# Kernel tuning notes

Hardware: AMD Instinct MI355X
Metric: run time of the kernel (lower is better)

## Reference

```python
"""One hybrid decoder layer: parallel Mamba-2 SSD and stick-breaking attention branches merged by per-channel sigmoid gates (Griffin-style), followed by a causal ConvFFN.

Inputs : x (BATCH, SEQ, D_MODEL) float32 plus per-layer parameters stacked on a leading DEPTH axis.
Output : (BATCH, SEQ, D_MODEL).

Layer:
  u   = RMSNorm(x)
  P   = u @ w_in  -> [z | x_ssm, B, C | dt | q | k | v | gate logits]
  y1  = W_ssm_out( GroupRMSNorm( SSD(conv(x_ssm,B,C), dt) * silu(z) ) )
  y2  = W_att_out( StickBreaking(QKnorm(q), QKnorm(k), v) )
  x   = x + W_o( sigmoid(g1) * y1 + sigmoid(g2) * y2 )
  x   = x + W_down( silu(dwconv3(u2 W_a)) * (u2 W_b) ),  u2 = RMSNorm(x)
"""
import math
import jax, jax.numpy as jnp
from jax import lax
import numpy as np

D_MODEL = 2048
BATCH = 2
SEQ = 4096
DEPTH = 1

SSM_EXPAND = 2
D_INNER = SSM_EXPAND * D_MODEL
SSM_HEAD_DIM = 64
SSM_HEADS = D_INNER // SSM_HEAD_DIM
SSM_GROUPS = 8
SSM_HEADS_PER_GROUP = SSM_HEADS // SSM_GROUPS
SSM_STATE = 128
SSM_CONV = 4
SSM_CONV_DIM = D_INNER + 2 * SSM_GROUPS * SSM_STATE
CHUNK = 128
SB_HEADS = 16
SB_HEAD_DIM = 128
SB_WIDTH = SB_HEADS * SB_HEAD_DIM
Q_BLOCK = 128
N_BRANCHES = 2
FFN_DIM = 5632
FFN_CONV = 3
EPS = 1e-6

_SPLIT_SIZES = [D_INNER, SSM_CONV_DIM, SSM_HEADS, SB_WIDTH, SB_WIDTH, SB_WIDTH, N_BRANCHES * D_MODEL]
D_IN_PROJ = sum(_SPLIT_SIZES)
SPLIT_IDX = [int(v) for v in np.cumsum(_SPLIT_SIZES)[:-1]]


def rms_norm(x, w):
    xf = x.astype(jnp.float32)
    y = xf * lax.rsqrt(jnp.mean(xf * xf, axis=-1, keepdims=True) + EPS)
    return (y * w.astype(jnp.float32)).astype(x.dtype)


def causal_dwconv(x, w, b):
    K = w.shape[0]
    S = x.shape[1]
    xp = jnp.pad(x, ((0, 0), (K - 1, 0), (0, 0)))
    y = b
    for k in range(K):
        y = y + w[k] * xp[:, k:k + S, :]
    return y


def ssd_chunked(x, dt, a_neg, Bm, Cm):
    """Mamba-2 SSD, chunked form.
    x (b,l,h,p), dt (b,l,h), a_neg (h), Bm/Cm (b,l,g,n) -> y (b,l,h,p)."""
    b, l, h, p = x.shape
    G, E, N = SSM_GROUPS, SSM_HEADS_PER_GROUP, SSM_STATE
    nc = l // CHUNK
    dtype = x.dtype
    xc = x.reshape(b, nc, CHUNK, G, E, p)
    dtc = dt.reshape(b, nc, CHUNK, G, E)
    Bc = Bm.reshape(b, nc, CHUNK, G, N)
    Cc = Cm.reshape(b, nc, CHUNK, G, N)
    a = dtc.astype(jnp.float32) * a_neg.reshape(G, E).astype(jnp.float32)
    a = jnp.moveaxis(a, 2, -1)
    acs = jnp.cumsum(a, axis=-1)
    idx = jnp.arange(CHUNK)
    causal = idx[:, None] >= idx[None, :]
    seg = acs[..., :, None] - acs[..., None, :]
    Lmat = jnp.exp(jnp.where(causal, seg, -jnp.inf)).astype(dtype)
    xdt = xc * dtc[..., None]
    cb = jnp.einsum('bcqgn,bcsgn->bcgqs', Cc, Bc)
    y_diag = jnp.einsum('bcgqs,bcgeqs,bcsgep->bcqgep', cb, Lmat, xdt)
    decay_states = jnp.exp(acs[..., -1:] - acs).astype(dtype)
    states = jnp.einsum('bcsgn,bcges,bcsgep->bcgepn', Bc, decay_states, xdt)
    chunk_decay = jnp.exp(acs[..., -1]).astype(dtype)

    def step(hstate, inp):
        s_c, d_c = inp
        return hstate * d_c[..., None, None] + s_c, hstate

    h0 = jnp.zeros((b, G, E, p, N), dtype)
    _, prev = lax.scan(step, h0, (jnp.moveaxis(states, 1, 0), jnp.moveaxis(chunk_decay, 1, 0)))
    prev = jnp.moveaxis(prev, 0, 1)
    y_off = jnp.einsum('bcqgn,bcgepn,bcgeq->bcqgep', Cc, prev, jnp.exp(acs).astype(dtype))
    return (y_diag + y_off).reshape(b, l, h, p)


def stick_breaking_attention(q, k, v):
    """q,k,v (b,h,S,d). A[t,s] = sigmoid(z_ts) * prod_{s<j<t} (1 - sigmoid(z_tj)), s < t."""
    b, h, S, d = q.shape
    nb = S // Q_BLOCK
    scale = 1.0 / math.sqrt(d)
    key_pos = jnp.arange(S)

    def block(i):
        start = i * Q_BLOCK
        qb = lax.dynamic_slice_in_dim(q, start, Q_BLOCK, axis=2)
        z = jnp.einsum('bhqd,bhkd->bhqk', qb, k).astype(jnp.float32) * scale
        q_pos = start + jnp.arange(Q_BLOCK)
        mask = key_pos[None, :] < q_pos[:, None]
        log_beta = jax.nn.log_sigmoid(z)
        log_keep = jnp.where(mask, jax.nn.log_sigmoid(-z), 0.0)
        later = lax.cumsum(log_keep, axis=log_keep.ndim - 1, reverse=True) - log_keep
        att = jnp.where(mask, jnp.exp(log_beta + later), 0.0)
        return jnp.einsum('bhqk,bhkd->bhqd', att.astype(v.dtype), v)

    out = lax.map(block, jnp.arange(nb))
    return jnp.moveaxis(out, 0, 2).reshape(b, h, S, d)


def setup_inputs(seed: int = 0) -> dict:
    key = jax.random.key(seed)
    ks = jax.random.split(key, 24)
    f32 = jnp.float32
    L = DEPTH

    def nrm(k, shape, scale):
        return jax.random.normal(k, shape, f32) * scale

    x = jax.random.normal(ks[0], (BATCH, SEQ, D_MODEL), f32)
    norm1_w = 1.0 + nrm(ks[1], (L, D_MODEL), 0.01)
    w_in = nrm(ks[2], (L, D_MODEL, D_IN_PROJ), D_MODEL ** -0.5)
    conv_ssm_w = nrm(ks[3], (L, SSM_CONV, SSM_CONV_DIM), SSM_CONV ** -0.5)
    conv_ssm_b = nrm(ks[4], (L, SSM_CONV_DIM), 0.01)
    dt0 = jnp.exp(jax.random.uniform(ks[5], (L, SSM_HEADS), f32, math.log(1e-3), math.log(1e-1)))
    dt_bias = dt0 + jnp.log(-jnp.expm1(-dt0))
    a_log = jnp.log(jax.random.uniform(ks[6], (L, SSM_HEADS), f32, 1.0, 16.0))
    d_skip = 1.0 + nrm(ks[7], (L, SSM_HEADS), 0.01)
    ssm_norm_w = 1.0 + nrm(ks[8], (L, D_INNER), 0.01)
    q_norm_w = 1.0 + nrm(ks[9], (L, SB_HEAD_DIM), 0.01)
    k_norm_w = 1.0 + nrm(ks[10], (L, SB_HEAD_DIM), 0.01)
    gate_b = nrm(ks[11], (L, N_BRANCHES * D_MODEL), 0.01)
    w_ssm_out = nrm(ks[12], (L, D_INNER, D_MODEL), D_INNER ** -0.5)
    w_att_out = nrm(ks[13], (L, SB_WIDTH, D_MODEL), SB_WIDTH ** -0.5)
    w_o = nrm(ks[14], (L, D_MODEL, D_MODEL), D_MODEL ** -0.5)
    norm2_w = 1.0 + nrm(ks[15], (L, D_MODEL), 0.01)
    w_up = nrm(ks[16], (L, D_MODEL, 2 * FFN_DIM), D_MODEL ** -0.5)
    conv_ffn_w = nrm(ks[17], (L, FFN_CONV, FFN_DIM), FFN_CONV ** -0.5)
    conv_ffn_b = nrm(ks[18], (L, FFN_DIM), 0.01)
    w_down = nrm(ks[19], (L, FFN_DIM, D_MODEL), FFN_DIM ** -0.5)
    return {"x": x, "norm1_w": norm1_w, "w_in": w_in, "conv_ssm_w": conv_ssm_w,
            "conv_ssm_b": conv_ssm_b, "dt_bias": dt_bias, "a_log": a_log, "d_skip": d_skip,
            "ssm_norm_w": ssm_norm_w, "q_norm_w": q_norm_w, "k_norm_w": k_norm_w,
            "gate_b": gate_b, "w_ssm_out": w_ssm_out, "w_att_out": w_att_out, "w_o": w_o,
            "norm2_w": norm2_w, "w_up": w_up, "conv_ffn_w": conv_ffn_w,
            "conv_ffn_b": conv_ffn_b, "w_down": w_down}


def reference(x, norm1_w, w_in, conv_ssm_w, conv_ssm_b, dt_bias, a_log, d_skip,
              ssm_norm_w, q_norm_w, k_norm_w, gate_b, w_ssm_out, w_att_out, w_o,
              norm2_w, w_up, conv_ffn_w, conv_ffn_b, w_down):
    b, S, _ = x.shape
    for l in range(DEPTH):
        u = rms_norm(x, norm1_w[l])
        proj = u @ w_in[l]
        z, xbc, dt_raw, q, k, v, gate_logits = jnp.split(proj, SPLIT_IDX, axis=-1)

        xbc = jax.nn.silu(causal_dwconv(xbc, conv_ssm_w[l], conv_ssm_b[l]))
        xs, Bm, Cm = jnp.split(xbc, [D_INNER, D_INNER + SSM_GROUPS * SSM_STATE], axis=-1)
        dt = jax.nn.softplus(dt_raw + dt_bias[l])
        a_neg = -jnp.exp(a_log[l])
        xs_h = xs.reshape(b, S, SSM_HEADS, SSM_HEAD_DIM)
        y = ssd_chunked(xs_h, dt, a_neg,
                        Bm.reshape(b, S, SSM_GROUPS, SSM_STATE),
                        Cm.reshape(b, S, SSM_GROUPS, SSM_STATE))
        y = y + d_skip[l][:, None] * xs_h
        y = y.reshape(b, S, D_INNER) * jax.nn.silu(z)
        y = rms_norm(y.reshape(b, S, SSM_GROUPS, D_INNER // SSM_GROUPS),
                     ssm_norm_w[l].reshape(SSM_GROUPS, D_INNER // SSM_GROUPS)).reshape(b, S, D_INNER)
        y_ssm = y @ w_ssm_out[l]

        qh = rms_norm(q.reshape(b, S, SB_HEADS, SB_HEAD_DIM), q_norm_w[l]).transpose(0, 2, 1, 3)
        kh = rms_norm(k.reshape(b, S, SB_HEADS, SB_HEAD_DIM), k_norm_w[l]).transpose(0, 2, 1, 3)
        vh = v.reshape(b, S, SB_HEADS, SB_HEAD_DIM).transpose(0, 2, 1, 3)
        att = stick_breaking_attention(qh, kh, vh)
        y_att = att.transpose(0, 2, 1, 3).reshape(b, S, SB_WIDTH) @ w_att_out[l]

        gates = jax.nn.sigmoid(gate_logits + gate_b[l]).reshape(b, S, N_BRANCHES, D_MODEL)
        mixed = gates[:, :, 0, :] * y_ssm + gates[:, :, 1, :] * y_att
        x = x + mixed @ w_o[l]

        u2 = rms_norm(x, norm2_w[l])
        up = u2 @ w_up[l]
        a_in, g_in = jnp.split(up, [FFN_DIM], axis=-1)
        a_in = causal_dwconv(a_in, conv_ffn_w[l], conv_ffn_b[l])
        x = x + (jax.nn.silu(a_in) * g_in) @ w_down[l]
    return x
```

## Files before the change

### kernel.hip

```cpp
#include <hip/hip_runtime.h>
#include <hip/hip_cooperative_groups.h>
#include <cstdio>
#include <cstdint>
namespace cg = cooperative_groups;
#ifndef MK_N_LAUNCHES
#define MK_N_LAUNCHES 1
#endif
#include <hip/hip_runtime.h>
#include <cstdio>
#include <cstdint>
namespace pg8 {
#define PG8_LAS __attribute__((address_space(3)))
typedef unsigned short bf16_t;
typedef short bf16x8 __attribute__((ext_vector_type(8)));
typedef float f32x4 __attribute__((ext_vector_type(4)));
typedef unsigned u32x4 __attribute__((ext_vector_type(4)));
constexpr int BM = 256, BK = 64, HALF = 128, HTB = HALF * BK * 2  , STAGE_BYTES = 8 * HTB, NXCD = 8, WGM = 8;

__host__ __device__ __forceinline__ int lds_byte(int r, int c) { const int st = (r >> 4) * 2 + (c >> 5), rr = r & 15, cc = c & 31, ob = rr * 64 + cc * 2; return st * 1024 + (ob ^ (((ob >> 9) & 1) << 5)); }
__host__ __device__ __forceinline__ void stage_rc(int b, int& R, int& C) { const int st = b / 1024, sb = b % 1024, swz = sb ^ (((sb >> 9) & 1) << 5); R = (st >> 1) * 16 + swz / 64; C = (st & 1) * 32 + (swz % 64) / 2; }
__host__ __device__ __forceinline__ int perm32(int rho) { const int n = rho >> 4, i = rho & 15; return 8 * (i >> 2) + 4 * n + (i & 3); }

struct Unit { int pm, pn; };
struct Gemm { const bf16_t* A; const bf16_t* Bt; int M, N, K; };
// ... 193 lines not shown
typedef float f32x16 __attribute__((ext_vector_type(16)));
typedef unsigned u32x4 __attribute__((ext_vector_type(4)));
typedef LAS unsigned char* lptr;
constexpr int NTHR = 512, NWAVES = 8;
constexpr int BATCH = 2, SEQ = 4096, DM = 2048, MTOK = BATCH * SEQ;
constexpr int DIN = 4096, NPROJ = 20736;
constexpr int OFF_Z = 0, OFF_XBC = 4096, OFF_Q = 10240, OFF_K = 12288, OFF_V = 14336, OFF_G = 16384, OFF_DT = 20480;
constexpr int FFN = 5632, NUP = 2 * FFN;
constexpr float EPS = 1e-6f;
constexpr size_t MiB = 1u << 20;
constexpr size_t WS_CTL = 0, WS_WIN = 1 * MiB, WS_WSSM = 82 * MiB, WS_WATT = 98 * MiB, WS_WO = 106 * MiB, WS_WUP = 114 * MiB, WS_WDN = 158 * MiB,
                 WS_U = 180 * MiB, WS_Y = 212 * MiB, WS_PROJ = 276 * MiB, WS_END = 600 * MiB;
constexpr size_t WS_ST = WS_WIN  , WS_MIX = WS_WIN  , WS_UP = WS_PROJ  , WS_H = WS_PROJ + 176 * MiB  ;
constexpr size_t CTL_ROWSS = 0, CTL_CD = 65536, CTL_BAR = 131072, CTL_BAR_BYTES = 16384;
constexpr int LDS_BYTES = 150 * 1024;

DI unsigned pk2(float lo, float hi) { return pg8::cvt_pk_bf16(lo, hi); }
DI float bflo(unsigned w) { return __uint_as_float(w << 16); }
DI float bfhi(unsigned w) { return __uint_as_float(w & 0xffff0000u); }
DI float bf1(bf16_t h) { return __uint_as_float((unsigned)h << 16); }
DI float wave_sum(float v) {
#pragma unroll
    for (int o = 1; o < 64; o <<= 1) v += __shfl_xor(v, o);
    return v;
}
DI float siluf_(float v) { return v / (1.0f + __expf(-v)); }
DI float softplusf_(float v) { return fmaxf(v, 0.f) + log1pf(__expf(-fabsf(v))); }
#define MFMA32(a, b, c) __builtin_amdgcn_mfma_f32_32x32x16_bf16((a), (b), (c), 0, 0, 0)
DI int crow(int r, int hi) { return (r & 3) + 8 * (r >> 2) + 4 * hi; }
typedef short v4i16_t __attribute__((ext_vector_type(4)));
DI s16x4 trread(lptr p) { return __builtin_bit_cast(s16x4, __builtin_amdgcn_ds_read_tr16_b64_v4i16((LAS v4i16_t*)p)); }
DI bf16x8 trfrag(lptr plo, lptr phi) { const s16x4 a = trread(plo), b = trread(phi); return __builtin_shufflevector(a, b, 0, 1, 2, 3, 4, 5, 6, 7); }
DI int tr_off(int lane, int rs) { const int i = lane & 15; return (i >> 2) * rs + (((lane >> 4) & 1) * 16 + (i & 3) * 4) * 2; }

struct Args { const float* in[20]; float* out; unsigned char* ws; int ph_lo, ph_hi; };

DI void p0_transpose_item(const float* W, int K, int N, bf16_t* WT, LAS float* scr, int item, int lane, bool winmap) {
    const int nblk = N / 32, kb = item / nblk, nb = item % nblk, k0 = 64 * kb, n0 = 32 * nb;
    int d0 = n0;
    if (winmap) { if (n0 >= 10304) d0 = n0 - 64; else if (n0 >= 10240) d0 = OFF_DT + (n0 - 10240); }
#pragma unroll 8
    for (int i = 0; i < 32; ++i) { const int kk = 2 * i + (lane >> 5); scr[kk * 33 + (lane & 31)] = W[(size_t)(k0 + kk) * N + n0 + (lane & 31)]; }
    asm volatile("s_waitcnt lgkmcnt(0)" ::: "memory");
    const int c = lane & 7;
#pragma unroll
    for (int j = 0; j < 4; ++j) { const int n = (lane >> 3) + 8 * j; const LAS float* s = scr + (8 * c) * 33 + n;
        u32x4 o; o.x = pk2(s[0 * 33], s[1 * 33]); o.y = pk2(s[2 * 33], s[3 * 33]); o.z = pk2(s[4 * 33], s[5 * 33]); o.w = pk2(s[6 * 33], s[7 * 33]);
        *(u32x4*)(WT + (size_t)(d0 + n) * K + k0 + 8 * c) = o; }
    asm volatile("s_waitcnt lgkmcnt(0)" ::: "memory");
}
DI void p0_prologue(const Args& a, lptr lds, int vcu, int G) {
    const int tid = threadIdx.x, lane = tid & 63, wave = tid >> 6;
    unsigned char* ws = a.ws;
    LAS float* scr = (LAS float*)(lds + wave * 16384);
    const int gw = vcu * NWAVES + wave, NGW = G * NWAVES;
    const int gt = blockIdx.x * NTHR + tid, NGT = G * NTHR;
    for (int i = gt; i < MTOK; i += NGT) ((float*)(ws + WS_CTL + CTL_ROWSS))[i] = 0.f;
    { u32x4* p = (u32x4*)((bf16_t*)(ws + WS_WIN) + (size_t)20544 * DM); const int n16 = 192 * DM * 2 / 16; for (int i = gt; i < n16; i += NGT) p[i] = (u32x4){0u, 0u, 0u, 0u}; }
    constexpr int I_IN = (DM / 64) * (20544 / 32), I_SSM = (DIN / 64) * (DM / 32), I_ATT = (DM / 64) * (DM / 32), I_O = I_ATT, I_UP = (DM / 64) * (NUP / 32), I_DN = (FFN / 64) * (DM / 32);
    constexpr int NITEMS = I_IN + I_SSM + I_ATT + I_O + I_UP + I_DN;
    for (int it = gw; it < NITEMS; it += NGW) {
        int r = it;
        if (r < I_IN)  { p0_transpose_item(a.in[2], DM, 20544, (bf16_t*)(ws + WS_WIN), scr, r, lane, true); continue; } r -= I_IN;
        if (r < I_SSM) { p0_transpose_item(a.in[12], DIN, DM, (bf16_t*)(ws + WS_WSSM), scr, r, lane, false); continue; } r -= I_SSM;
        if (r < I_ATT) { p0_transpose_item(a.in[13], DM, DM, (bf16_t*)(ws + WS_WATT), scr, r, lane, false); continue; } r -= I_ATT;
        if (r < I_O)   { p0_transpose_item(a.in[14], DM, DM, (bf16_t*)(ws + WS_WO), scr, r, lane, false); continue; } r -= I_O;
        if (r < I_UP)  { p0_transpose_item(a.in[16], DM, NUP, (bf16_t*)(ws + WS_WUP), scr, r, lane, false); continue; } r -= I_UP;
        p0_transpose_item(a.in[19], FFN, DM, (bf16_t*)(ws + WS_WDN), scr, r, lane, false);
    }
    const float* x = a.in[0]; const float* nw = a.in[1]; bf16_t* U = (bf16_t*)(ws + WS_U);
    for (int m = gw; m < MTOK; m += NGW) {
        const f32x4* xr = (const f32x4*)(x + (size_t)m * DM) + lane;
        f32x4 v[8]; float s = 0.f;
#pragma unroll
        for (int j = 0; j < 8; ++j) { v[j] = xr[64 * j]; s += (v[j].x * v[j].x + v[j].y * v[j].y) + (v[j].z * v[j].z + v[j].w * v[j].w); }
        const float r = 1.0f / sqrtf(wave_sum(s) * (1.0f / DM) + EPS);
        unsigned long long* o8 = (unsigned long long*)(U + (size_t)m * DM) + lane;
#pragma unroll
        for (int j = 0; j < 8; ++j) { const f32x4 w = ((const f32x4*)nw)[64 * j + lane];
            o8[64 * j] = (unsigned long long)pk2(v[j].x * r * w.x, v[j].y * r * w.y) | ((unsigned long long)pk2(v[j].z * r * w.z, v[j].w * r * w.w) << 32); }
    }
}

DI void conv_item(const bf16_t* srow, int seq0, int col, const float* cw, const float* cb, int tg, lptr dst, int rs, int dbyte, const LAS float* scale) {
    const int ch = col - OFF_XBC;
    float w[4][8], bs[8], h0[8], h1[8], h2[8];
#pragma unroll
    for (int k = 0; k < 4; ++k) { const f32x4 a = *(const f32x4*)(cw + (size_t)k * 6144 + ch), b = *(const f32x4*)(cw + (size_t)k * 6144 + ch + 4);
        w[k][0] = a.x; w[k][1] = a.y; w[k][2] = a.z; w[k][3] = a.w; w[k][4] = b.x; w[k][5] = b.y; w[k][6] = b.z; w[k][7] = b.w; }
    { const f32x4 a = *(const f32x4*)(cb + ch), b = *(const f32x4*)(cb + ch + 4); bs[0] = a.x; bs[1] = a.y; bs[2] = a.z; bs[3] = a.w; bs[4] = b.x; bs[5] = b.y; bs[6] = b.z; bs[7] = b.w; }
    const int t0 = tg * 8;
    u32x4 raw[11];
#pragma unroll
    for (int i = 0; i < 11; ++i) { const int t = t0 - 3 + i; const bool ok = (seq0 + t) >= 0; raw[i] = *(const u32x4*)(srow + (ptrdiff_t)(ok ? t : 0) * NPROJ + col); if (!ok) raw[i] = (u32x4){0u, 0u, 0u, 0u}; }
#define CV_UNPACK(dstv, r_) do { dstv[0] = bflo(r_.x); dstv[1] = bfhi(r_.x); dstv[2] = bflo(r_.y); dstv[3] = bfhi(r_.y); dstv[4] = bflo(r_.z); dstv[5] = bfhi(r_.z); dstv[6] = bflo(r_.w); dstv[7] = bfhi(r_.w); } while (0)
    CV_UNPACK(h0, raw[0]); CV_UNPACK(h1, raw[1]); CV_UNPACK(h2, raw[2]);
#pragma unroll
    for (int tt = 0; tt < 8; ++tt) {
        float cur[8], y[8]; CV_UNPACK(cur, raw[3 + tt]);
        const float sc = scale ? scale[t0 + tt] : 1.0f;
#pragma unroll
        for (int j = 0; j < 8; ++j) { const float v = bs[j] + w[0][j] * h0[j] + w[1][j] * h1[j] + w[2][j] * h2[j] + w[3][j] * cur[j]; y[j] = siluf_(v) * sc; h0[j] = h1[j]; h1[j] = h2[j]; h2[j] = cur[j]; }
        u32x4 o; o.x = pk2(y[0], y[1]); o.y = pk2(y[2], y[3]); o.z = pk2(y[4], y[5]); o.w = pk2(y[6], y[7]);
        *(LAS u32x4*)(dst + (t0 + tt) * rs + dbyte) = o;
    }
#undef CV_UNPACK
}

DI void ssd_dt(const Args& a, const bf16_t* srow, int g, LAS float* dtv, LAS float* acs, float* cd_out) {
    const int lane = threadIdx.x & 63, e = threadIdx.x >> 6, head = g * 8 + e;
    const float bias = a.in[5][head], A = -__expf(a.in[6][head]);
    const float d0 = softplusf_(bf1(srow[(size_t)(2 * lane) * NPROJ + OFF_DT + head]) + bias), d1 = softplusf_(bf1(srow[(size_t)(2 * lane + 1) * NPROJ + OFF_DT + head]) + bias);
    const float a0 = d0 * A, a1 = d1 * A; float inc = a0 + a1;
#pragma unroll
    for (int o = 1; o < 64; o <<= 1) { const float t = __shfl_up(inc, o); if (lane >= o) inc += t; }
    dtv[e * 128 + 2 * lane] = d0; dtv[e * 128 + 2 * lane + 1] = d1;
    acs[e * 128 + 2 * lane] = inc - a1; acs[e * 128 + 2 * lane + 1] = inc;
    if (cd_out && lane == 63) cd_out[head] = __expf(inc);
}

DI void ssd_states_unit(const Args& a, lptr lds, int b, int c, int g) {
    int tid_ = threadIdx.x; asm volatile("" : "+v"(tid_));
    const int tid = tid_, lane = tid & 63, wid = __builtin_amdgcn_readfirstlane(tid >> 6), r32 = lane & 31, hi = lane >> 5;
    const bf16_t* proj = (const bf16_t*)(a.ws + WS_PROJ);
    const bf16_t* srow = proj + (size_t)(b * SEQ + c * 128) * NPROJ;
    const int seq0 = c * 128;
    constexpr int RSB = 288, RSX = 544;
    lptr Bn = lds, Xn = lds + 128 * RSB; LAS float* dtv = (LAS float*)(lds + 128 * RSB + 128 * RSX); LAS float* acs = dtv + 1024; LAS float* wsc = acs + 1024;
    float* cd = (float*)(a.ws + WS_CTL + CTL_CD) + (size_t)(b * 32 + c) * 64;
    ssd_dt(a, srow, g, dtv, acs, cd);
    __syncthreads();
    for (int i = tid; i < 1024; i += NTHR) { const int e = i >> 7; wsc[i] = dtv[i] * __expf(acs[e * 128 + 127] - acs[i]); }
    if (tid < 256) conv_item(srow, seq0, OFF_XBC + DIN + g * 128 + (tid & 15) * 8, a.in[3], a.in[4], tid >> 4, Bn, RSB, (tid & 15) * 16, nullptr);
    bf16_t* ST = (bf16_t*)(a.ws + WS_ST) + (size_t)((b * 32 + c) * 64 + g * 8) * 8192;
    const int tro_b = tr_off(lane, RSB), tro_x = tr_off(lane, RSX);
    for (int r = 0; r < 2; ++r) {
        __syncthreads();
        { const int cc = tid & 31, tg = tid >> 5, e = r * 4 + (cc >> 3);
          conv_item(srow, seq0, OFF_XBC + g * 512 + r * 256 + cc * 8, a.in[3], a.in[4], tg, Xn, RSX, cc * 16, wsc + e * 128); }
        __syncthreads();
        const int hl = wid >> 1, nh = wid & 1;
        f32x16 acc[2][2];
#pragma unroll
        for (int i = 0; i < 2; ++i)
#pragma unroll
            for (int j = 0; j < 2; ++j)
#pragma unroll
                for (int k = 0; k < 16; ++k) acc[i][j][k] = 0.f;
#pragma unroll 2
        for (int ks = 0; ks < 8; ++ks) {
            const int krow = 16 * ks + 8 * hi;
            bf16x8 af[2], bfr[2];
#pragma unroll
            for (int pb = 0; pb < 2; ++pb) { lptr p = Xn + krow * RSX + (hl * 64 + 32 * pb) * 2 + tro_x; af[pb] = trfrag(p, p + 4 * RSX); }
#pragma unroll
            for (int nb = 0; nb < 2; ++nb) { lptr p = Bn + krow * RSB + (64 * nh + 32 * nb) * 2 + tro_b; bfr[nb] = trfrag(p, p + 4 * RSB); }
#pragma unroll
            for (int pb = 0; pb < 2; ++pb)
#pragma unroll
                for (int nb = 0; nb < 2; ++nb) acc[pb][nb] = MFMA32(af[pb], bfr[nb], acc[pb][nb]);
        }
        bf16_t* dst = ST + (size_t)(r * 4 + hl) * 8192;
#pragma unroll
        for (int pb = 0; pb < 2; ++pb)
#pragma unroll
            for (int nb = 0; nb < 2; ++nb)
#pragma unroll
                for (int i = 0; i < 16; ++i) { const unsigned w = pk2(acc[pb][nb][i], 0.f); dst[(32 * pb + crow(i, hi)) * 128 + 64 * nh + 32 * nb + r32] = (bf16_t)(w & 0xffffu); }
    }
    __syncthreads();
}

DI void attn_unit(const Args& a, lptr lds, int b, int h, int qb) {
    int tid_ = threadIdx.x; asm volatile("" : "+v"(tid_));
    const int tid = tid_, lane = tid & 63, wid = __builtin_amdgcn_readfirstlane(tid >> 6), r32 = lane & 31, hi = lane >> 5;
    const bf16_t* proj = (const bf16_t*)(a.ws + WS_PROJ);
    bf16_t* att = (bf16_t*)(a.ws + WS_U);
    const size_t rowbase = (size_t)b * SEQ; const int q0 = qb * 256;
    constexpr int RSK = 272, RSV = 288;
    lptr Qs = lds, Ks = lds, Vs = lds + 64 * RSK;
    const int dc = tid & 15, rsub = tid >> 4;
    float wn[8];
    { const f32x4 w0 = *(const f32x4*)(a.in[9] + dc * 8), w1 = *(const f32x4*)(a.in[9] + dc * 8 + 4); const float sc = 0.08838834764831845f * 1.4426950408889634f;
      wn[0] = w0.x * sc; wn[1] = w0.y * sc; wn[2] = w0.z * sc; wn[3] = w0.w * sc; wn[4] = w1.x * sc; wn[5] = w1.y * sc; wn[6] = w1.z * sc; wn[7] = w1.w * sc; }
#pragma unroll 2
    for (int i = 0; i < 8; ++i) { const int row = rsub + 32 * i;
        const u32x4 r_ = *(const u32x4*)(proj + (rowbase + q0 + row) * NPROJ + OFF_Q + h * 128 + dc * 8);
        float f[8] = {bflo(r_.x), bfhi(r_.x), bflo(r_.y), bfhi(r_.y), bflo(r_.z), bfhi(r_.z), bflo(r_.w), bfhi(r_.w)};
        float ss = 0.f;
#pragma unroll
        for (int j = 0; j < 8; ++j) ss += f[j] * f[j];
        ss += __shfl_xor(ss, 1); ss += __shfl_xor(ss, 2); ss += __shfl_xor(ss, 4); ss += __shfl_xor(ss, 8);
        const float rn = 1.0f / sqrtf(ss * (1.0f / 128.0f) + EPS);
        u32x4 o; o.x = pk2(f[0] * rn * wn[0], f[1] * rn * wn[1]); o.y = pk2(f[2] * rn * wn[2], f[3] * rn * wn[3]); o.z = pk2(f[4] * rn * wn[4], f[5] * rn * wn[5]); o.w = pk2(f[6] * rn * wn[6], f[7] * rn * wn[7]);
        *(LAS u32x4*)(Qs + row * RSK + dc * 16) = o; }
    __syncthreads();
    bf16x8 qf[8];
#pragma unroll
    for (int ds = 0; ds < 8; ++ds) qf[ds] = *(const LAS bf16x8*)(Qs + (wid * 32 + r32) * RSK + (16 * ds + 8 * hi) * 2);
    __syncthreads();
    { const f32x4 w0 = *(const f32x4*)(a.in[10] + dc * 8), w1 = *(const f32x4*)(a.in[10] + dc * 8 + 4);
      wn[0] = w0.x; wn[1] = w0.y; wn[2] = w0.z; wn[3] = w0.w; wn[4] = w1.x; wn[5] = w1.y; wn[6] = w1.z; wn[7] = w1.w; }
    f32x16 o[4];
#pragma unroll
    for (int d0 = 0; d0 < 4; ++d0)
#pragma unroll
        for (int k = 0; k < 16; ++k) o[d0][k] = 0.f;
    float R = 0.f;
    LAS int* flags = (LAS int*)(lds + 256 * RSK);
    if (lane == 0) flags[wid] = 0;
    bool mydone = false;
    const int qw0 = q0 + wid * 32, qpos = qw0 + r32;
    const int ntiles = (q0 + 256) / 64;
    const bf16_t* kvbase = proj + rowbase * NPROJ + h * 128 + dc * 8;
    u32x4 kreg[2], vreg[2];
#define AT_PREFETCH(kt) do { _Pragma("unroll") for (int i_ = 0; i_ < 2; ++i_) { const bf16_t* p_ = kvbase + (size_t)((kt) * 64 + rsub + 32 * i_) * NPROJ; \
        kreg[i_] = *(const u32x4*)(p_ + OFF_K); vreg[i_] = *(const u32x4*)(p_ + OFF_V); } } while (0)
    AT_PREFETCH(ntiles - 1);
    const int tro_v = tr_off(lane, RSV);
    for (int kt = ntiles - 1; kt >= 0; --kt) {
#pragma unroll
        for (int i = 0; i < 2; ++i) { const int key = rsub + 32 * i; const u32x4 r_ = kreg[i];
            float f[8] = {bflo(r_.x), bfhi(r_.x), bflo(r_.y), bfhi(r_.y), bflo(r_.z), bfhi(r_.z), bflo(r_.w), bfhi(r_.w)};
// ... 14 lines not shown
                const int kb0 = key0 + 32 * blk;
                if (kb0 < qw0 + 31) {
                    f32x16 z;
#pragma unroll
                    for (int k = 0; k < 16; ++k) z[k] = 0.f;
#pragma unroll
                    for (int ds = 0; ds < 8; ++ds) { const bf16x8 kf = *(const LAS bf16x8*)(Ks + (32 * blk + r32) * RSK + (16 * ds + 8 * hi) * 2); z = MFMA32(kf, qf[ds], z); }
                    float lk[16], lb[16];
#pragma unroll
                    for (int i = 0; i < 16; ++i) { const float zz = z[i]; const float l1p = __builtin_amdgcn_logf(1.0f + __builtin_amdgcn_exp2f(-fabsf(zz)));
                        const float lbv = fminf(zz, 0.f) - l1p, lkv = lbv - zz; const bool valid = (kb0 + crow(i, hi)) < qpos;
                        lk[i] = valid ? lkv : 0.f; lb[i] = valid ? lbv : -INFINITY; }
                    float suf[16], gs[4], pgs[4], aft[4];
#pragma unroll
                    for (int j = 0; j < 4; ++j) { suf[4 * j + 3] = 0.f; suf[4 * j + 2] = lk[4 * j + 3]; suf[4 * j + 1] = suf[4 * j + 2] + lk[4 * j + 2]; suf[4 * j] = suf[4 * j + 1] + lk[4 * j + 1]; gs[j] = suf[4 * j] + lk[4 * j]; }
#pragma unroll
                    for (int j = 0; j < 4; ++j) pgs[j] = __shfl_xor(gs[j], 32);
                    const float T0 = gs[0] + pgs[0], T1 = gs[1] + pgs[1], T2 = gs[2] + pgs[2], T3 = gs[3] + pgs[3];
                    const float SP2 = T3, SP1 = SP2 + T2, SP0 = SP1 + T1, total = SP0 + T0;
                    aft[3] = 0.f; aft[2] = SP2; aft[1] = SP1; aft[0] = SP0;
                    if (hi == 0) {
#pragma unroll
                        for (int j = 0; j < 4; ++j) aft[j] += pgs[j]; }
                    float p[16];
#pragma unroll
                    for (int i = 0; i < 16; ++i) p[i] = __builtin_amdgcn_exp2f(lb[i] + (R + aft[i >> 2] + suf[i]));
                    R += total;
                    bf16x8 pa[2];
#pragma unroll
                    for (int s = 0; s < 2; ++s) { u32x4 w; w.x = pk2(p[8 * s], p[8 * s + 1]); w.y = pk2(p[8 * s + 2], p[8 * s + 3]); w.z = pk2(p[8 * s + 4], p[8 * s + 5]); w.w = pk2(p[8 * s + 6], p[8 * s + 7]); pa[s] = __builtin_bit_cast(bf16x8, w); }
#pragma unroll
                    for (int s = 0; s < 2; ++s)
#pragma unroll
                        for (int d0 = 0; d0 < 4; ++d0) { lptr vp = Vs + (32 * blk + 16 * s + 4 * hi) * RSV + (32 * d0) * 2 + tro_v; const bf16x8 vf = trfrag(vp, vp + 8 * RSV); o[d0] = MFMA32(pa[s], vf, o[d0]); }
                }
            }
            mydone = __all(R < -150.1f);
            if (mydone && lane == 0) flags[wid] = 1;
        }
        __syncthreads();
        { int alld = 1;
#pragma unroll
          for (int w = 0; w < 8; ++w) alld &= flags[w];
          if (alld) break; }
    }
    __syncthreads();
#undef AT_PREFETCH
    bf16_t* orow = att + (rowbase + qw0) * DM + h * 128 + r32;
#pragma unroll
    for (int d0 = 0; d0 < 4; ++d0)
#pragma unroll
        for (int i = 0; i < 16; ++i) { const unsigned w = pk2(o[d0][i], 0.f); orow[(size_t)crow(i, hi) * DM + 32 * d0] = (bf16_t)(w & 0xffffu); }
}

DI void ssd_scan(const Args& a) {
    bf16_t* ST = (bf16_t*)(a.ws + WS_ST); const float* cd = (const float*)(a.ws + WS_CTL + CTL_CD);
    const int NIT = BATCH * 64 * 8192 / 8;
    for (int it = blockIdx.x * NTHR + threadIdx.x; it < NIT; it += gridDim.x * NTHR) {
        const int b = it / (64 * 1024), rem = it % (64 * 1024), head = rem / 1024;
        float run[8];
#pragma unroll
        for (int j = 0; j < 8; ++j) run[j] = 0.f;
        u32x4* p = (u32x4*)(ST + (size_t)b * 32 * 64 * 8192 + (size_t)rem * 8);
        for (int c = 0; c < 32; ++c) {
            const u32x4 v = p[(size_t)c * (64 * 8192 / 8)]; const float d = cd[(b * 32 + c) * 64 + head];
            u32x4 o; o.x = pk2(run[0], run[1]); o.y = pk2(run[2], run[3]); o.z = pk2(run[4], run[5]); o.w = pk2(run[6], run[7]);
            p[(size_t)c * (64 * 8192 / 8)] = o;
            run[0] = run[0] * d + bflo(v.x); run[1] = run[1] * d + bfhi(v.x); run[2] = run[2] * d + bflo(v.y); run[3] = run[3] * d + bfhi(v.y);
            run[4] = run[4] * d + bflo(v.z); run[5] = run[5] * d + bfhi(v.z); run[6] = run[6] * d + bflo(v.w); run[7] = run[7] * d + bfhi(v.w);
        }
    }
}

DI void ssd_out_unit(const Args& a, lptr lds, int b, int c, int g) {
    int tid_ = threadIdx.x; asm volatile("" : "+v"(tid_));
    const int tid = tid_, lane = tid & 63, wid = __builtin_amdgcn_readfirstlane(tid >> 6), r32 = lane & 31, hi = lane >> 5;
    const bf16_t* proj = (const bf16_t*)(a.ws + WS_PROJ);
    const size_t row0 = (size_t)b * SEQ + c * 128;
    const bf16_t* srow = proj + row0 * NPROJ;
    const int seq0 = c * 128;
    constexpr int RSC = 272, RSF = 528, RSX = 288;
    lptr Cn = lds, CBf = lds + 128 * RSC, Bn = CBf + 128 * RSF, Xn = Bn; LAS float* dtv = (LAS float*)(Bn + 128 * RSX); LAS float* acs = dtv + 1024;
    bf16_t* Y = (bf16_t*)(a.ws + WS_Y);
    ssd_dt(a, srow, g, dtv, acs, nullptr);
    if (tid < 256) conv_item(srow, seq0, OFF_XBC + DIN + 1024 + g * 128 + (tid & 15) * 8, a.in[3], a.in[4], tid >> 4, Cn, RSC, (tid & 15) * 16, nullptr);
    else { const int t2 = tid - 256; conv_item(srow, seq0, OFF_XBC + DIN + g * 128 + (t2 & 15) * 8, a.in[3], a.in[4], t2 >> 4, Bn, RSC, (t2 & 15) * 16, nullptr); }
    __syncthreads();
    { const int qbk = wid >> 1;
#pragma unroll
      for (int sbi = 0; sbi < 2; ++sbi) { const int sb = 2 * (wid & 1) + sbi;
        if (sb <= qbk) {
            f32x16 acc;
#pragma unroll
            for (int k = 0; k < 16; ++k) acc[k] = 0.f;
#pragma unroll
            for (int ks = 0; ks < 8; ++ks) { const bf16x8 af = *(const LAS bf16x8*)(Cn + (32 * qbk + r32) * RSC + (16 * ks + 8 * hi) * 2), bf_ = *(const LAS bf16x8*)(Bn + (32 * sb + r32) * RSC + (16 * ks + 8 * hi) * 2);
                acc = MFMA32(af, bf_, acc); }
#pragma unroll
            for (int i = 0; i < 16; ++i) *(LAS float*)(CBf + (32 * qbk + crow(i, hi)) * RSF + (32 * sb + r32) * 4) = acc[i];
        } } }
    const int tro_x = tr_off(lane, RSX);
    const bf16_t* PV = (const bf16_t*)(a.ws + WS_ST) + (size_t)((b * 32 + c) * 64 + g * 8) * 8192;
    for (int r = 0; r < 4; ++r) {
        __syncthreads();
        if (tid < 256) conv_item(srow, seq0, OFF_XBC + g * 512 + r * 128 + (tid & 15) * 8, a.in[3], a.in[4], tid >> 4, Xn, RSX, (tid & 15) * 16, nullptr);
        __syncthreads();
        const int hl = wid >> 2, e = 2 * r + hl, head = g * 8 + e, qbk = wid & 3, q = 32 * qbk + r32;
        f32x16 acc[2];
#pragma unroll
        for (int pb = 0; pb < 2; ++pb)
#pragma unroll
            for (int k = 0; k < 16; ++k) acc[pb][k] = 0.f;
        const bf16_t* pv = PV + (size_t)e * 8192;
        bf16x8 pvf[8][2];
#pragma unroll
        for (int ks = 0; ks < 8; ++ks)
#pragma unroll
            for (int pb = 0; pb < 2; ++pb) pvf[ks][pb] = *(const bf16x8*)(pv + (32 * pb + r32) * 128 + 16 * ks + 8 * hi);
#pragma unroll
        for (int ks = 0; ks < 8; ++ks) { const bf16x8 af = *(const LAS bf16x8*)(Cn + q * RSC + (16 * ks + 8 * hi) * 2);
#pragma unroll
            for (int pb = 0; pb < 2; ++pb) acc[pb] = MFMA32(af, pvf[ks][pb], acc[pb]); }
#pragma unroll
        for (int i = 0; i < 16; ++i) { const float sc = __expf(acs[e * 128 + 32 * qbk + crow(i, hi)]); acc[0][i] *= sc; acc[1][i] *= sc; }
        const float aq = acs[e * 128 + q];
        for (int ks = 0; ks <= 2 * qbk + 1; ++ks) {
            const int s0 = 16 * ks + 8 * hi;
            const f32x4 c0 = *(const LAS f32x4*)(CBf + q * RSF + s0 * 4), c1 = *(const LAS f32x4*)(CBf + q * RSF + s0 * 4 + 16);
            const f32x4 a0 = *(const LAS f32x4*)(acs + e * 128 + s0), a1 = *(const LAS f32x4*)(acs + e * 128 + s0 + 4);
            const f32x4 d0 = *(const LAS f32x4*)(dtv + e * 128 + s0), d1 = *(const LAS f32x4*)(dtv + e * 128 + s0 + 4);
            float m[8];
#pragma unroll
            for (int j = 0; j < 4; ++j) { m[j] = (s0 + j <= q) ? c0[j] * __expf(aq - a0[j]) * d0[j] : 0.f; m[4 + j] = (s0 + 4 + j <= q) ? c1[j] * __expf(aq - a1[j]) * d1[j] : 0.f; }
            u32x4 w; w.x = pk2(m[0], m[1]); w.y = pk2(m[2], m[3]); w.z = pk2(m[4], m[5]); w.w = pk2(m[6], m[7]);
            const bf16x8 af = __builtin_bit_cast(bf16x8, w);
#pragma unroll
            for (int pb = 0; pb < 2; ++pb) { lptr p = Xn + (16 * ks + 8 * hi) * RSX + (hl * 64 + 32 * pb) * 2 + tro_x; const bf16x8 xf = trfrag(p, p + 4 * RSX); acc[pb] = MFMA32(af, xf, acc[pb]); }
        }
        const float dsk = a.in[7][head];
#pragma unroll
        for (int pb = 0; pb < 2; ++pb)
#pragma unroll
            for (int i = 0; i < 16; ++i) { const int qq = 32 * qbk + crow(i, hi), col = e * 64 + 32 * pb + r32;
                const float xv = bf1(*(const LAS bf16_t*)(Xn + qq * RSX + (hl * 64 + 32 * pb + r32) * 2));
                const float zv = bf1(srow[(size_t)qq * NPROJ + OFF_Z + g * 512 + col]);
                const float y = (acc[pb][i] + dsk * xv) * siluf_(zv);
                Y[(row0 + qq) * DIN + g * 512 + col] = (bf16_t)(pk2(y, 0.f) & 0xffffu); }
    }
    __builtin_amdgcn_fence(__ATOMIC_RELEASE, "workgroup");
    __syncthreads();
    __builtin_amdgcn_fence(__ATOMIC_ACQUIRE, "workgroup");
    { const float* nw = a.in[8] + g * 512 + lane * 8; const f32x4 w0 = *(const f32x4*)nw, w1 = *(const f32x4*)(nw + 4);
      for (int t = wid * 16; t < wid * 16 + 16; ++t) { u32x4* p = (u32x4*)(Y + (row0 + t) * DIN + g * 512 + lane * 8); const u32x4 v = *p;
        float f[8] = {bflo(v.x), bfhi(v.x), bflo(v.y), bfhi(v.y), bflo(v.z), bfhi(v.z), bflo(v.w), bfhi(v.w)}; float ss = 0.f;
#pragma unroll
        for (int j = 0; j < 8; ++j) ss += f[j] * f[j];
        const float rn = 1.0f / sqrtf(wave_sum(ss) * (1.0f / 512.0f) + EPS);
        u32x4 o; o.x = pk2(f[0] * rn * w0.x, f[1] * rn * w0.y); o.y = pk2(f[2] * rn * w0.z, f[3] * rn * w0.w); o.z = pk2(f[4] * rn * w1.x, f[5] * rn * w1.y); o.w = pk2(f[6] * rn * w1.z, f[7] * rn * w1.w);
        *p = o; } }
    __syncthreads();
}

DI void ffn_gate(const Args& a) {
    const bf16_t* UP = (const bf16_t*)(a.ws + WS_UP); bf16_t* H = (bf16_t*)(a.ws + WS_H);
    const float* cw = a.in[17]; const float* cb = a.in[18];
    constexpr int NCC = FFN / 8, RUN = 8, NRUN = SEQ / RUN, NIT = BATCH * NRUN * NCC;
    for (int it = blockIdx.x * NTHR + threadIdx.x; it < NIT; it += gridDim.x * NTHR) {
        const int cc = it % NCC, rr = it / NCC, b = rr / NRUN, t0 = (rr % NRUN) * RUN, col = cc * 8;
        const bf16_t* src = UP + ((size_t)b * SEQ + t0) * NUP + col;
        u32x4 ra[RUN + 2], rg[RUN];
#pragma unroll
        for (int i = 0; i < RUN + 2; ++i) { const int t = i - 2; const bool ok = (t0 + t) >= 0; ra[i] = *(const u32x4*)(src + (ptrdiff_t)(ok ? t : 0) * NUP); if (!ok) ra[i] = (u32x4){0u, 0u, 0u, 0u}; }
#pragma unroll
        for (int i = 0; i < RUN; ++i) rg[i] = *(const u32x4*)(src + (size_t)i * NUP + FFN);
        float w[3][8], bs[8], h0[8], h1[8];
#pragma unroll
        for (int k = 0; k < 3; ++k) { const f32x4 x0 = *(const f32x4*)(cw + (size_t)k * FFN + col), x1 = *(const f32x4*)(cw + (size_t)k * FFN + col + 4);
            w[k][0] = x0.x; w[k][1] = x0.y; w[k][2] = x0.z; w[k][3] = x0.w; w[k][4] = x1.x; w[k][5] = x1.y; w[k][6] = x1.z; w[k][7] = x1.w; }
        { const f32x4 x0 = *(const f32x4*)(cb + col), x1 = *(const f32x4*)(cb + col + 4); bs[0] = x0.x; bs[1] = x0.y; bs[2] = x0.z; bs[3] = x0.w; bs[4] = x1.x; bs[5] = x1.y; bs[6] = x1.z; bs[7] = x1.w; }
#define FG_UNPACK(dstv, r_) do { dstv[0] = bflo(r_.x); dstv[1] = bfhi(r_.x); dstv[2] = bflo(r_.y); dstv[3] = bfhi(r_.y); dstv[4] = bflo(r_.z); dstv[5] = bfhi(r_.z); dstv[6] = bflo(r_.w); dstv[7] = bfhi(r_.w); } while (0)
        FG_UNPACK(h0, ra[0]); FG_UNPACK(h1, ra[1]);
#pragma unroll
        for (int tt = 0; tt < RUN; ++tt) {
            float cur[8], gv[8], y[8]; FG_UNPACK(cur, ra[2 + tt]); FG_UNPACK(gv, rg[tt]);
#pragma unroll
            for (int j = 0; j < 8; ++j) { const float v = bs[j] + w[0][j] * h0[j] + w[1][j] * h1[j] + w[2][j] * cur[j]; y[j] = siluf_(v) * gv[j]; h0[j] = h1[j]; h1[j] = cur[j]; }
            u32x4 o; o.x = pk2(y[0], y[1]); o.y = pk2(y[2], y[3]); o.z = pk2(y[4], y[5]); o.w = pk2(y[6], y[7]);
            *(u32x4*)(H + ((size_t)b * SEQ + t0 + tt) * FFN + col) = o;
        }
#undef FG_UNPACK
    }
}

typedef __attribute__((address_space(1))) unsigned gu32;
#define XB_TMO      128
#define XB_XCNT(j)  (256  + 64 * (j))
#define XB_XSUB(j)  (1280 + 64 * (j))
#define XB_XGEN(j)  (2304 + 64 * (j))
#define XB_TOP      3328
#define XB_TOPGEN   3392
#define XCD_BAR_WORDS 3456
#define XB_SPIN_CAP (1u << 18)

__device__ __forceinline__ unsigned xb_ld(unsigned* p)              { return __hip_atomic_load(p, __ATOMIC_RELAXED, __HIP_MEMORY_SCOPE_AGENT); }
__device__ __forceinline__ unsigned xb_add(unsigned* p, unsigned v) { return __hip_atomic_fetch_add(p, v, __ATOMIC_RELAXED, __HIP_MEMORY_SCOPE_AGENT); }
__device__ __forceinline__ unsigned xb_xcc_id() { return (unsigned)__builtin_amdgcn_s_getreg((3 << 11) | 20) & 0xFu; }
#define XB_SPIN(cond, bar) do { unsigned _sp = 0; while (cond) { __builtin_amdgcn_s_sleep(1); \
    if ((++_sp & 255u) == 0u) { if (xb_ld(&(bar)[XB_TMO])) break; if (_sp > XB_SPIN_CAP) { atomicAdd(&(bar)[XB_TMO], 1u); break; } } } } while (0)

struct XcdBarrier {
    unsigned* bar; unsigned x;
    volatile LAS unsigned* st;
};

__device__ __forceinline__ XcdBarrier xcd_barrier_post(unsigned* bar, volatile LAS unsigned* st) {
    XcdBarrier b; b.bar = bar; b.x = xb_xcc_id(); b.st = st;
    if (threadIdx.x == 0) (void)xb_add(&bar[XB_XCNT(b.x)], 1u);
    return b;
}
__device__ __forceinline__ void xcd_barrier_complete(unsigned* bar, unsigned x, unsigned& nloc, unsigned& nx) {
    const unsigned G = gridDim.x * gridDim.y * gridDim.z;
    unsigned sum, cnt, mine, sp = 0u;
    for (;;) {
        sum = 0u; cnt = 0u; mine = 0u;
#pragma unroll
        for (unsigned j = 0; j < 16; ++j) { const unsigned c = xb_ld(&bar[XB_XCNT(j)]); sum += c; cnt += (c > 0u) ? 1u : 0u; mine = (j == x) ? c : mine; }
        if (sum == G) break;
        __builtin_amdgcn_s_sleep(1);
        if ((++sp & 255u) == 0u) { if (xb_ld(&bar[XB_TMO])) break; if (sp > XB_SPIN_CAP) { atomicAdd(&bar[XB_TMO], 1u); break; } }
    }
    nloc = mine > 0u ? mine : 1u; nx = cnt > 0u ? cnt : 1u;
}

__device__ __forceinline__ void xcd_barrier(const XcdBarrier& b) {
    asm volatile("s_waitcnt vmcnt(0)" ::: "memory");
    __syncthreads();
    if (threadIdx.x == 0) {
        unsigned* bar = b.bar;
        __builtin_amdgcn_s_waitcnt(0);
        unsigned nloc = b.st[0], nx = b.st[1];
        if (nloc == 0u) { xcd_barrier_complete(bar, b.x, nloc, nx); b.st[0] = nloc; b.st[1] = nx; }
        const unsigned old = xb_add(&bar[XB_XSUB(b.x)], 1u);
// ... 133 lines not shown
```

Before: 1.953 ms.

## Prefetch SSD conv inputs into registers and move silu gate into norm pass

The causal-conv helper is split into a load phase and a compute phase, so the global loads for B/C/X conv inputs are issued early (before the dt scan, and the next X slice during the MFMA loop) and overlap with other work. The chunk-output kernel now has all 512 threads do the X conv with 4 timesteps each instead of half the threads doing 8. The silu(z) gating is moved from the scattered per-element epilogue into the vectorised group-RMSNorm pass with 16-byte z loads. This raises register pressure from the held raw buffers, which may hurt occupancy.

```diff
diff --git a/kernel.hip b/kernel.hip
--- a/kernel.hip
+++ b/kernel.hip
@@ -299,21 +299,21 @@
     }
 }
 
-DI void conv_item(const bf16_t* srow, int seq0, int col, const float* cw, const float* cb, int tg, lptr dst, int rs, int dbyte, const LAS float* scale) {
+template <int NT> DI void conv_load(u32x4 (&raw)[NT + 3], const bf16_t* srow, int seq0, int col, int t0) {
+#pragma unroll
+    for (int i = 0; i < NT + 3; ++i) { const int t = t0 - 3 + i; const bool ok = (seq0 + t) >= 0; raw[i] = *(const u32x4*)(srow + (ptrdiff_t)(ok ? t : 0) * NPROJ + col); if (!ok) raw[i] = (u32x4){0u, 0u, 0u, 0u}; }
+}
+template <int NT> DI void conv_compute(const u32x4 (&raw)[NT + 3], int col, const float* cw, const float* cb, int t0, lptr dst, int rs, int dbyte, const LAS float* scale) {
     const int ch = col - OFF_XBC;
     float w[4][8], bs[8], h0[8], h1[8], h2[8];
 #pragma unroll
     for (int k = 0; k < 4; ++k) { const f32x4 a = *(const f32x4*)(cw + (size_t)k * 6144 + ch), b = *(const f32x4*)(cw + (size_t)k * 6144 + ch + 4);
         w[k][0] = a.x; w[k][1] = a.y; w[k][2] = a.z; w[k][3] = a.w; w[k][4] = b.x; w[k][5] = b.y; w[k][6] = b.z; w[k][7] = b.w; }
     { const f32x4 a = *(const f32x4*)(cb + ch), b = *(const f32x4*)(cb + ch + 4); bs[0] = a.x; bs[1] = a.y; bs[2] = a.z; bs[3] = a.w; bs[4] = b.x; bs[5] = b.y; bs[6] = b.z; bs[7] = b.w; }
-    const int t0 = tg * 8;
-    u32x4 raw[11];
-#pragma unroll
-    for (int i = 0; i < 11; ++i) { const int t = t0 - 3 + i; const bool ok = (seq0 + t) >= 0; raw[i] = *(const u32x4*)(srow + (ptrdiff_t)(ok ? t : 0) * NPROJ + col); if (!ok) raw[i] = (u32x4){0u, 0u, 0u, 0u}; }
 #define CV_UNPACK(dstv, r_) do { dstv[0] = bflo(r_.x); dstv[1] = bfhi(r_.x); dstv[2] = bflo(r_.y); dstv[3] = bfhi(r_.y); dstv[4] = bflo(r_.z); dstv[5] = bfhi(r_.z); dstv[6] = bflo(r_.w); dstv[7] = bfhi(r_.w); } while (0)
     CV_UNPACK(h0, raw[0]); CV_UNPACK(h1, raw[1]); CV_UNPACK(h2, raw[2]);
 #pragma unroll
-    for (int tt = 0; tt < 8; ++tt) {
+    for (int tt = 0; tt < NT; ++tt) {
         float cur[8], y[8]; CV_UNPACK(cur, raw[3 + tt]);
         const float sc = scale ? scale[t0 + tt] : 1.0f;
 #pragma unroll
@@ -345,17 +345,21 @@
     constexpr int RSB = 288, RSX = 544;
     lptr Bn = lds, Xn = lds + 128 * RSB; LAS float* dtv = (LAS float*)(lds + 128 * RSB + 128 * RSX); LAS float* acs = dtv + 1024; LAS float* wsc = acs + 1024;
     float* cd = (float*)(a.ws + WS_CTL + CTL_CD) + (size_t)(b * 32 + c) * 64;
+    const int bcol = OFF_XBC + DIN + g * 128 + (tid & 15) * 8, xcc = tid & 31, xtg = tid >> 5;
+    u32x4 rawB[11], rawX[11];
+    if (tid < 256) conv_load<8>(rawB, srow, seq0, bcol, (tid >> 4) * 8);
+    conv_load<8>(rawX, srow, seq0, OFF_XBC + g * 512 + xcc * 8, xtg * 8);
     ssd_dt(a, srow, g, dtv, acs, cd);
     __syncthreads();
     for (int i = tid; i < 1024; i += NTHR) { const int e = i >> 7; wsc[i] = dtv[i] * __expf(acs[e * 128 + 127] - acs[i]); }
-    if (tid < 256) conv_item(srow, seq0, OFF_XBC + DIN + g * 128 + (tid & 15) * 8, a.in[3], a.in[4], tid >> 4, Bn, RSB, (tid & 15) * 16, nullptr);
+    if (tid < 256) conv_compute<8>(rawB, bcol, a.in[3], a.in[4], (tid >> 4) * 8, Bn, RSB, (tid & 15) * 16, nullptr);
     bf16_t* ST = (bf16_t*)(a.ws + WS_ST) + (size_t)((b * 32 + c) * 64 + g * 8) * 8192;
     const int tro_b = tr_off(lane, RSB), tro_x = tr_off(lane, RSX);
     for (int r = 0; r < 2; ++r) {
         __syncthreads();
-        { const int cc = tid & 31, tg = tid >> 5, e = r * 4 + (cc >> 3);
-          conv_item(srow, seq0, OFF_XBC + g * 512 + r * 256 + cc * 8, a.in[3], a.in[4], tg, Xn, RSX, cc * 16, wsc + e * 128); }
+        conv_compute<8>(rawX, OFF_XBC + g * 512 + r * 256 + xcc * 8, a.in[3], a.in[4], xtg * 8, Xn, RSX, xcc * 16, wsc + (r * 4 + (xcc >> 3)) * 128);
         __syncthreads();
+        if (r == 0) conv_load<8>(rawX, srow, seq0, OFF_XBC + g * 512 + 256 + xcc * 8, xtg * 8);
         const int hl = wid >> 1, nh = wid & 1;
         f32x16 acc[2][2];
 #pragma unroll
@@ -536,9 +540,13 @@
     constexpr int RSC = 272, RSF = 528, RSX = 288;
     lptr Cn = lds, CBf = lds + 128 * RSC, Bn = CBf + 128 * RSF, Xn = Bn; LAS float* dtv = (LAS float*)(Bn + 128 * RSX); LAS float* acs = dtv + 1024;
     bf16_t* Y = (bf16_t*)(a.ws + WS_Y);
+    const int cbcol = OFF_XBC + DIN + (tid < 256 ? 1024 : 0) + g * 128 + (tid & 15) * 8, cbt0 = ((tid & 255) >> 4) * 8;
+    const int xcol = OFF_XBC + g * 512 + (tid & 15) * 8, xt0 = (tid >> 4) * 4;
+    u32x4 rawCB[11], rawX[7];
+    conv_load<8>(rawCB, srow, seq0, cbcol, cbt0);
+    conv_load<4>(rawX, srow, seq0, xcol, xt0);
     ssd_dt(a, srow, g, dtv, acs, nullptr);
-    if (tid < 256) conv_item(srow, seq0, OFF_XBC + DIN + 1024 + g * 128 + (tid & 15) * 8, a.in[3], a.in[4], tid >> 4, Cn, RSC, (tid & 15) * 16, nullptr);
-    else { const int t2 = tid - 256; conv_item(srow, seq0, OFF_XBC + DIN + g * 128 + (t2 & 15) * 8, a.in[3], a.in[4], t2 >> 4, Bn, RSC, (t2 & 15) * 16, nullptr); }
+    conv_compute<8>(rawCB, cbcol, a.in[3], a.in[4], cbt0, tid < 256 ? Cn : Bn, RSC, (tid & 15) * 16, nullptr);
     __syncthreads();
     { const int qbk = wid >> 1;
 #pragma unroll
@@ -556,21 +564,22 @@
     const int tro_x = tr_off(lane, RSX);
     const bf16_t* PV = (const bf16_t*)(a.ws + WS_ST) + (size_t)((b * 32 + c) * 64 + g * 8) * 8192;
     for (int r = 0; r < 4; ++r) {
+        const int hl = wid >> 2, e = 2 * r + hl, head = g * 8 + e, qbk = wid & 3, q = 32 * qbk + r32;
         __syncthreads();
-        if (tid < 256) conv_item(srow, seq0, OFF_XBC + g * 512 + r * 128 + (tid & 15) * 8, a.in[3], a.in[4], tid >> 4, Xn, RSX, (tid & 15) * 16, nullptr);
-        __syncthreads();
-        const int hl = wid >> 2, e = 2 * r + hl, head = g * 8 + e, qbk = wid & 3, q = 32 * qbk + r32;
-        f32x16 acc[2];
-#pragma unroll
-        for (int pb = 0; pb < 2; ++pb)
-#pragma unroll
-            for (int k = 0; k < 16; ++k) acc[pb][k] = 0.f;
         const bf16_t* pv = PV + (size_t)e * 8192;
         bf16x8 pvf[8][2];
 #pragma unroll
         for (int ks = 0; ks < 8; ++ks)
 #pragma unroll
             for (int pb = 0; pb < 2; ++pb) pvf[ks][pb] = *(const bf16x8*)(pv + (32 * pb + r32) * 128 + 16 * ks + 8 * hi);
+        conv_compute<4>(rawX, xcol + r * 128, a.in[3], a.in[4], xt0, Xn, RSX, (tid & 15) * 16, nullptr);
+        __syncthreads();
+        if (r < 3) conv_load<4>(rawX, srow, seq0, xcol + (r + 1) * 128, xt0);
+        f32x16 acc[2];
+#pragma unroll
+        for (int pb = 0; pb < 2; ++pb)
+#pragma unroll
+            for (int k = 0; k < 16; ++k) acc[pb][k] = 0.f;
 #pragma unroll
         for (int ks = 0; ks < 8; ++ks) { const bf16x8 af = *(const LAS bf16x8*)(Cn + q * RSC + (16 * ks + 8 * hi) * 2);
 #pragma unroll
@@ -597,21 +606,28 @@
 #pragma unroll
             for (int i = 0; i < 16; ++i) { const int qq = 32 * qbk + crow(i, hi), col = e * 64 + 32 * pb + r32;
                 const float xv = bf1(*(const LAS bf16_t*)(Xn + qq * RSX + (hl * 64 + 32 * pb + r32) * 2));
-                const float zv = bf1(srow[(size_t)qq * NPROJ + OFF_Z + g * 512 + col]);
-                const float y = (acc[pb][i] + dsk * xv) * siluf_(zv);
+                const float y = acc[pb][i] + dsk * xv;
                 Y[(row0 + qq) * DIN + g * 512 + col] = (bf16_t)(pk2(y, 0.f) & 0xffffu); }
     }
     __builtin_amdgcn_fence(__ATOMIC_RELEASE, "workgroup");
     __syncthreads();
     __builtin_amdgcn_fence(__ATOMIC_ACQUIRE, "workgroup");
     { const float* nw = a.in[8] + g * 512 + lane * 8; const f32x4 w0 = *(const f32x4*)nw, w1 = *(const f32x4*)(nw + 4);
-      for (int t = wid * 16; t < wid * 16 + 16; ++t) { u32x4* p = (u32x4*)(Y + (row0 + t) * DIN + g * 512 + lane * 8); const u32x4 v = *p;
-        float f[8] = {bflo(v.x), bfhi(v.x), bflo(v.y), bfhi(v.y), bflo(v.z), bfhi(v.z), bflo(v.w), bfhi(v.w)}; float ss = 0.f;
-#pragma unroll
-        for (int j = 0; j < 8; ++j) ss += f[j] * f[j];
-        const float rn = 1.0f / sqrtf(wave_sum(ss) * (1.0f / 512.0f) + EPS);
-        u32x4 o; o.x = pk2(f[0] * rn * w0.x, f[1] * rn * w0.y); o.y = pk2(f[2] * rn * w0.z, f[3] * rn * w0.w); o.z = pk2(f[4] * rn * w1.x, f[5] * rn * w1.y); o.w = pk2(f[6] * rn * w1.z, f[7] * rn * w1.w);
-        *p = o; } }
+      for (int t4 = wid * 16; t4 < wid * 16 + 16; t4 += 4) {
+        u32x4 yv[4], zv[4];
+#pragma unroll
+        for (int k = 0; k < 4; ++k) { yv[k] = *(const u32x4*)(Y + (row0 + t4 + k) * DIN + g * 512 + lane * 8); zv[k] = *(const u32x4*)(srow + (size_t)(t4 + k) * NPROJ + OFF_Z + g * 512 + lane * 8); }
+#pragma unroll
+        for (int k = 0; k < 4; ++k) {
+            float f[8] = {bflo(yv[k].x), bfhi(yv[k].x), bflo(yv[k].y), bfhi(yv[k].y), bflo(yv[k].z), bfhi(yv[k].z), bflo(yv[k].w), bfhi(yv[k].w)};
+            const float zz[8] = {bflo(zv[k].x), bfhi(zv[k].x), bflo(zv[k].y), bfhi(zv[k].y), bflo(zv[k].z), bfhi(zv[k].z), bflo(zv[k].w), bfhi(zv[k].w)};
+            float ss = 0.f;
+#pragma unroll
+            for (int j = 0; j < 8; ++j) { f[j] *= siluf_(zz[j]); ss += f[j] * f[j]; }
+            const float rn = 1.0f / sqrtf(wave_sum(ss) * (1.0f / 512.0f) + EPS);
+            u32x4 o; o.x = pk2(f[0] * rn * w0.x, f[1] * rn * w0.y); o.y = pk2(f[2] * rn * w0.z, f[3] * rn * w0.w); o.z = pk2(f[4] * rn * w1.x, f[5] * rn * w1.y); o.w = pk2(f[6] * rn * w1.z, f[7] * rn * w1.w);
+            *(u32x4*)(Y + (row0 + t4 + k) * DIN + g * 512 + lane * 8) = o; }
+      } }
     __syncthreads();
 }
 
```

Result: faster. 1.841 ms (-5.8%).
